# Kernel tuning notes

Hardware: AMD Instinct MI355X
Metric: run time of the kernel (lower is better)

Reference implementation:

```python
"""Two-layer hybrid decoder trunk: interleaved and parallel token mixers, macaron SwiGLU, memory cross-attention.

Inputs:  x (BATCH, SEQ, D_MODEL) float32, mem (BATCH, 256, D_MODEL) float32, and per-layer parameters
         stacked on a leading layer axis (even-layer / odd-layer mixer parameters on their own axes).
Output:  (BATCH, SEQ, D_MODEL) float32.

Layer l (all mixing causal):
  x += 1/2 * SwiGLU_1(RMSNorm(x))
  even l: x += W_out [ sliding-window GQA + sinks + ALiBi heads | stick-breaking heads ](RMSNorm(x) @ W_in)
  odd  l: x += W_out DilatedMixture_{(128,1),(512,4),(2048,16)}(RMSNorm(x) @ W_in)
  x += CrossAttn(RMSNorm(x), RMSNorm(mem))      (4 heads into 256 memory tokens)
  x += 1/2 * SwiGLU_2(RMSNorm(x))
"""
import jax, jax.numpy as jnp
from jax import lax
import numpy as np

D_MODEL = 1024
BATCH = 4
SEQ = 4096
DEPTH = 2

HEAD_DIM = 64
BLOCK = 128
A_Q_HEADS = 8
A_KV_HEADS = 2
A_GROUP = A_Q_HEADS // A_KV_HEADS
A_WINDOW = 128
B_HEADS = 8
C_HEADS = 16
C_PATTERNS = ((128, 1), (512, 4), (2048, 16))
MEM_LEN = 256
X_HEADS = 4
X_HEAD_DIM = D_MODEL // X_HEADS
D_FF = 2816
RMS_EPS = 1e-6

A_Q_W = A_Q_HEADS * HEAD_DIM
A_KV_W = A_KV_HEADS * HEAD_DIM
B_W = B_HEADS * HEAD_DIM
EVEN_IN = A_Q_W + 2 * A_KV_W + 3 * B_W
EVEN_MIX = A_Q_W + B_W
ODD_IN = 3 * C_HEADS * HEAD_DIM
ODD_MIX = C_HEADS * HEAD_DIM


def rms_norm(x, g):
    xf = x.astype(jnp.float32)
    y = xf * lax.rsqrt(jnp.mean(xf * xf, axis=-1, keepdims=True) + RMS_EPS)
    return (y * g.astype(jnp.float32)).astype(x.dtype)


def alibi_slopes(n_heads):
    return jnp.asarray(2.0 ** (-8.0 * np.arange(1, n_heads + 1) / n_heads), dtype=jnp.float32)


def swiglu_ffn(x, w_gu, w_down):
    gate, up = jnp.split(x @ w_gu, 2, axis=-1)
    return (jax.nn.silu(gate) * up) @ w_down


def banded_attention(q, k, v, slopes, max_dist, step, sinks=None):
    b, l, hkv, g, dh = q.shape
    nb = -(-l // BLOCK)
    lp = nb * BLOCK
    pad = lp - l
    qb = jnp.pad(q, ((0, 0), (0, pad), (0, 0), (0, 0), (0, 0))).reshape(b, nb, BLOCK, hkv, g, dh)
    kv_pad = ((0, 0), (BLOCK, pad), (0, 0), (0, 0))
    k = jnp.pad(k, kv_pad).reshape(b, nb + 1, BLOCK, hkv, dh)
    v = jnp.pad(v, kv_pad).reshape(b, nb + 1, BLOCK, hkv, dh)
    kb = jnp.concatenate([k[:, :-1], k[:, 1:]], axis=2)
    vb = jnp.concatenate([v[:, :-1], v[:, 1:]], axis=2)
    s = jnp.einsum('bnqhgd,bnkhd->bnhgqk', qb, kb).astype(jnp.float32) * (dh ** -0.5)
    dist = jnp.arange(BLOCK)[:, None] + BLOCK - jnp.arange(2 * BLOCK)[None, :]
    kpos = jnp.arange(nb)[:, None] * BLOCK - BLOCK + jnp.arange(2 * BLOCK)[None, :]
    valid = (dist >= 0) & (dist <= max_dist) & (kpos[:, None, :] >= 0)
    bias = -(slopes.astype(jnp.float32) * step)[:, :, None, None] * dist.astype(jnp.float32)
    s = jnp.where(valid[None, :, None, None], s + bias[None, None], -jnp.inf)
    m = jnp.max(s, axis=-1)
    if sinks is not None:
        sk = sinks.astype(jnp.float32)[..., None]
        m = jnp.maximum(m, sk)
    p = jnp.exp(s - m[..., None])
    denom = jnp.sum(p, axis=-1)
    if sinks is not None:
        denom = denom + jnp.exp(sk - m)
    o = jnp.einsum('bnhgqk,bnkhd->bnqhgd', (p / denom[..., None]).astype(v.dtype), vb)
    lse = m + jnp.log(denom)
    o = o.reshape(b, lp, hkv, g, dh)[:, :l]
    lse = jnp.moveaxis(lse, -1, 2).reshape(b, lp, hkv, g)[:, :l]
    return o, lse


def stick_breaking_attention(q, k, v):
    b, s, h, dh = q.shape
    nb = s // BLOCK
    qb = q.reshape(b, nb, BLOCK, h, dh).transpose(1, 0, 2, 3, 4)
    spos = jnp.arange(s)
    scale = dh ** -0.5

    def one_block(args):
        i, qi = args
        z = jnp.einsum('bqhd,bkhd->bhqk', qi, k).astype(jnp.float32) * scale
        tpos = i * BLOCK + jnp.arange(BLOCK)
        strict = spos[None, :] < tpos[:, None]
        log_keep = jnp.where(strict, jax.nn.log_sigmoid(-z), 0.0)
        log_after = lax.cumsum(log_keep, axis=3, reverse=True) - log_keep
        a = jnp.where(strict, jnp.exp(jax.nn.log_sigmoid(z) + log_after), 0.0)
        return jnp.einsum('bhqk,bkhd->bqhd', a.astype(v.dtype), v)

    o = lax.map(one_block, (jnp.arange(nb), qb))
    return o.transpose(1, 0, 2, 3, 4).reshape(b, s, h, dh)


def dilated_attention(q, k, v, slopes):
    b, s, h, dh = q.shape
    outs, lses = [], []
    for window, dil in C_PATTERNS:
        sp = -(-s // dil) * dil
        ls = sp // dil

        def strided(t):
            t = jnp.pad(t, ((0, 0), (0, sp - s), (0, 0), (0, 0)))
            return t.reshape(b, ls, dil, h, dh).transpose(0, 2, 1, 3, 4).reshape(b * dil, ls, h, dh)

        o, lse = banded_attention(strided(q)[:, :, :, None], strided(k), strided(v),
                                  slopes[:, None], window // dil, dil)
        o = o[:, :, :, 0].reshape(b, dil, ls, h, dh).transpose(0, 2, 1, 3, 4).reshape(b, sp, h, dh)[:, :s]
        lse = lse[..., 0].reshape(b, dil, ls, h).transpose(0, 2, 1, 3).reshape(b, sp, h)[:, :s]
        outs.append(o)
        lses.append(lse)
    w = jax.nn.softmax(jnp.stack(lses), axis=0)
    o = jnp.sum(w[..., None] * jnp.stack(outs).astype(jnp.float32), axis=0)
    return o.astype(q.dtype)


def even_mixer(h, w_in, q_gain, k_gain, sinks, w_out):
    b, s, _ = h.shape
    cuts = np.cumsum([A_Q_W, A_KV_W, A_KV_W, B_W, B_W]).tolist()
    qa, ka, va, qb, kb, vb = jnp.split(h @ w_in, cuts, axis=-1)
    qa = rms_norm(qa.reshape(b, s, A_KV_HEADS, A_GROUP, HEAD_DIM), q_gain)
    ka = rms_norm(ka.reshape(b, s, A_KV_HEADS, HEAD_DIM), k_gain)
    va = va.reshape(b, s, A_KV_HEADS, HEAD_DIM)
    slopes_a = alibi_slopes(A_Q_HEADS).reshape(A_KV_HEADS, A_GROUP)
    o_a, _ = banded_attention(qa, ka, va, slopes_a, A_WINDOW - 1, 1,
                              sinks.reshape(A_KV_HEADS, A_GROUP))
    o_b = stick_breaking_attention(qb.reshape(b, s, B_HEADS, HEAD_DIM),
                                   kb.reshape(b, s, B_HEADS, HEAD_DIM),
                                   vb.reshape(b, s, B_HEADS, HEAD_DIM))
    o = jnp.concatenate([o_a.reshape(b, s, A_Q_W), o_b.reshape(b, s, B_W)], axis=-1)
    return o @ w_out


def odd_mixer(h, w_in, q_gain, k_gain, w_out):
    b, s, _ = h.shape
    qkv = (h @ w_in).reshape(b, s, 3, C_HEADS, HEAD_DIM)
    q = rms_norm(qkv[:, :, 0], q_gain)
    k = rms_norm(qkv[:, :, 1], k_gain)
    o = dilated_attention(q, k, qkv[:, :, 2], alibi_slopes(C_HEADS))
    return o.reshape(b, s, ODD_MIX) @ w_out


def memory_cross_attention(h, m, w_q, w_kv, q_gain, k_gain, w_o):
    b, s, _ = h.shape
    q = rms_norm((h @ w_q).reshape(b, s, X_HEADS, X_HEAD_DIM), q_gain)
    kv = (m @ w_kv).reshape(b, m.shape[1], 2, X_HEADS, X_HEAD_DIM)
    k = rms_norm(kv[:, :, 0], k_gain)
    v = kv[:, :, 1]
    sc = jnp.einsum('bqhd,bkhd->bhqk', q, k).astype(jnp.float32) * (X_HEAD_DIM ** -0.5)
    p = jax.nn.softmax(sc, axis=-1).astype(v.dtype)
    o = jnp.einsum('bhqk,bkhd->bqhd', p, v).reshape(b, s, X_HEADS * X_HEAD_DIM)
    return o @ w_o


def setup_inputs(seed: int = 0) -> dict:
    key = jax.random.key(seed)
    k = jax.random.split(key, 25)
    n_even = (DEPTH + 1) // 2
    n_odd = DEPTH // 2
    f32 = jnp.float32

    def dense(kk, shape, fan_in):
        return jax.random.normal(kk, shape, f32) * (fan_in ** -0.5)

    def gain(kk, shape):
        return 1.0 + 0.02 * jax.random.normal(kk, shape, f32)

    return {
        'x': jax.random.normal(k[0], (BATCH, SEQ, D_MODEL), f32),
        'mem': jax.random.normal(k[1], (BATCH, MEM_LEN, D_MODEL), f32),
        'ffn1_norm': gain(k[2], (DEPTH, D_MODEL)),
        'ffn1_w_gu': dense(k[3], (DEPTH, D_MODEL, 2 * D_FF), D_MODEL),
        'ffn1_w_down': dense(k[4], (DEPTH, D_FF, D_MODEL), D_FF),
        'mix_norm': gain(k[5], (DEPTH, D_MODEL)),
        'ev_w_in': dense(k[6], (n_even, D_MODEL, EVEN_IN), D_MODEL),
        'ev_q_gain': gain(k[7], (n_even, HEAD_DIM)),
        'ev_k_gain': gain(k[8], (n_even, HEAD_DIM)),
        'ev_sinks': 0.5 * jax.random.normal(k[9], (n_even, A_Q_HEADS), f32),
        'ev_w_out': dense(k[10], (n_even, EVEN_MIX, D_MODEL), EVEN_MIX),
        'od_w_in': dense(k[11], (n_odd, D_MODEL, ODD_IN), D_MODEL),
        'od_q_gain': gain(k[12], (n_odd, HEAD_DIM)),
        'od_k_gain': gain(k[13], (n_odd, HEAD_DIM)),
        'od_w_out': dense(k[14], (n_odd, ODD_MIX, D_MODEL), ODD_MIX),
        'xa_norm': gain(k[15], (DEPTH, D_MODEL)),
        'xa_mem_norm': gain(k[16], (DEPTH, D_MODEL)),
        'xa_w_q': dense(k[17], (DEPTH, D_MODEL, X_HEADS * X_HEAD_DIM), D_MODEL),
        'xa_w_kv': dense(k[18], (DEPTH, D_MODEL, 2 * X_HEADS * X_HEAD_DIM), D_MODEL),
        'xa_q_gain': gain(k[19], (DEPTH, X_HEAD_DIM)),
        'xa_k_gain': gain(k[20], (DEPTH, X_HEAD_DIM)),
        'xa_w_o': dense(k[21], (DEPTH, X_HEADS * X_HEAD_DIM, D_MODEL), X_HEADS * X_HEAD_DIM),
        'ffn2_norm': gain(k[22], (DEPTH, D_MODEL)),
        'ffn2_w_gu': dense(k[23], (DEPTH, D_MODEL, 2 * D_FF), D_MODEL),
        'ffn2_w_down': dense(k[24], (DEPTH, D_FF, D_MODEL), D_FF),
    }


def reference(x, mem, ffn1_norm, ffn1_w_gu, ffn1_w_down, mix_norm,
              ev_w_in, ev_q_gain, ev_k_gain, ev_sinks, ev_w_out,
              od_w_in, od_q_gain, od_k_gain, od_w_out,
              xa_norm, xa_mem_norm, xa_w_q, xa_w_kv, xa_q_gain, xa_k_gain, xa_w_o,
              ffn2_norm, ffn2_w_gu, ffn2_w_down):
    for layer in range(DEPTH):
        x = x + 0.5 * swiglu_ffn(rms_norm(x, ffn1_norm[layer]), ffn1_w_gu[layer], ffn1_w_down[layer])
        h = rms_norm(x, mix_norm[layer])
        if layer % 2 == 0:
            j = layer // 2
            x = x + even_mixer(h, ev_w_in[j], ev_q_gain[j], ev_k_gain[j], ev_sinks[j], ev_w_out[j])
        else:
            j = layer // 2
            x = x + odd_mixer(h, od_w_in[j], od_q_gain[j], od_k_gain[j], od_w_out[j])
        x = x + memory_cross_attention(rms_norm(x, xa_norm[layer]), rms_norm(mem, xa_mem_norm[layer]),
                                       xa_w_q[layer], xa_w_kv[layer], xa_q_gain[layer],
                                       xa_k_gain[layer], xa_w_o[layer])
        x = x + 0.5 * swiglu_ffn(rms_norm(x, ffn2_norm[layer]), ffn2_w_gu[layer], ffn2_w_down[layer])
    return x
```

## Files before the change

### kernel.hip

```cpp
#include <hip/hip_runtime.h>
#include <hip/hip_cooperative_groups.h>
#include <cstdio>
#include <cstdint>
namespace cg = cooperative_groups;

#define DI __device__ __forceinline__
typedef unsigned short bf16_t;
typedef short bf16x8 __attribute__((ext_vector_type(8)));
typedef short s16x4 __attribute__((ext_vector_type(4)));
typedef float f32x16 __attribute__((ext_vector_type(16)));
typedef __bf16 bf2_t __attribute__((ext_vector_type(2)));
typedef float f2_t __attribute__((ext_vector_type(2)));
typedef short v4i16_t __attribute__((ext_vector_type(4)));
#define MFMA(a, b, c) __builtin_amdgcn_mfma_f32_32x32x16_bf16((a), (b), (c), 0, 0, 0)

constexpr int T = 16384, S = 4096, D = 1024, DFF = 2816, NGU = 5632;
constexpr float EPS = 1e-6f;
constexpr float LOG2E = 1.4426950408889634f;
constexpr float LN2 = 0.6931471805599453f;

constexpr size_t SZ_GU = (size_t)NGU * D * 2, SZ_DN = (size_t)D * DFF * 2, SZ_MM = (size_t)D * D * 2;
constexpr size_t OFF_GU1 = 0;
constexpr size_t OFF_DN1 = OFF_GU1 + 2 * SZ_GU;
constexpr size_t OFF_GU2 = OFF_DN1 + 2 * SZ_DN;
constexpr size_t OFF_DN2 = OFF_GU2 + 2 * SZ_GU;
constexpr size_t OFF_WQ = OFF_DN2 + 2 * SZ_DN;
constexpr size_t OFF_WKV = OFF_WQ + 2 * SZ_MM;
constexpr size_t OFF_WO = OFF_WKV + 4 * SZ_MM;
constexpr size_t OFF_EVIN = OFF_WO + 2 * SZ_MM;
constexpr size_t OFF_EVOUT = OFF_EVIN + (size_t)2304 * D * 2;
constexpr size_t OFF_ODIN = OFF_EVOUT + SZ_MM;
constexpr size_t OFF_ODOUT = OFF_ODIN + (size_t)3072 * D * 2;
constexpr size_t OFF_XB = OFF_ODOUT + SZ_MM;
constexpr size_t OFF_BIG = OFF_XB + (size_t)T * D * 2;
constexpr size_t OFF_MEMB = OFF_BIG + (size_t)T * 3072 * 2;
constexpr size_t OFF_KN = OFF_MEMB + SZ_MM;
constexpr size_t OFF_VT = OFF_KN + 2 * SZ_MM;
constexpr size_t OFF_SSQ = OFF_VT + 2 * SZ_MM;
constexpr size_t OFF_SSQM = OFF_SSQ + (size_t)9 * T * 4;
constexpr size_t OFF_KMAX = OFF_SSQM + 4096;
constexpr size_t OFF_BAR = OFF_KMAX + 256;
constexpr size_t OFF_KF = OFF_BAR + 16384;
constexpr size_t WS_NEED = OFF_KF + 2 * SZ_MM;

#ifndef PROBE_MASK
#define PROBE_MASK 0
#endif
#ifndef PROBE_GEMM
#define PROBE_GEMM 0
#endif
constexpr int NTHR = 512;
constexpr int NST = 4;
constexpr int STAGE_B = 32768;
constexpr int OPB = 16384;
constexpr int LDS_BYTES = 147456;

struct Params { const float* in[25]; float* out; char* ws; };

DI unsigned pk2(float a, float b) { f2_t v = {a, b}; bf2_t r = __builtin_convertvector(v, bf2_t); return __builtin_bit_cast(unsigned, r); }
typedef unsigned v4u_t __attribute__((ext_vector_type(4)));
DI __amdgpu_buffer_rsrc_t wt_rsrc(const void* base, size_t bytes) { return __builtin_amdgcn_make_buffer_rsrc((void*)base, (short)0, (int)bytes, 0x00020000); }
DI void st16_wt(__amdgpu_buffer_rsrc_t r, size_t byteoff, uint4 v) { const v4u_t x = {v.x, v.y, v.z, v.w}; __builtin_amdgcn_raw_buffer_store_b128(x, r, (unsigned)byteoff, 0, 16); }
DI void st16f_wt(__amdgpu_buffer_rsrc_t r, size_t byteoff, float4 v) { const v4u_t x = {__float_as_uint(v.x), __float_as_uint(v.y), __float_as_uint(v.z), __float_as_uint(v.w)}; __builtin_amdgcn_raw_buffer_store_b128(x, r, (unsigned)byteoff, 0, 16); }
DI float bflo(unsigned w) { return __uint_as_float(w << 16); }
DI float bfhi(unsigned w) { return __uint_as_float(w & 0xffff0000u); }
DI int otid() { int t = threadIdx.x; asm volatile("" : "+v"(t)); return t; }
DI int crow(int i, int h) { return (i & 3) + 8 * (i >> 2) + 4 * h; }
DI float fexp2(float x) { return __builtin_amdgcn_exp2f(x); }
DI float flog2(float x) { return __builtin_amdgcn_logf(x); }

struct WJob { const float* src; bf16_t* dst; const float* gain; int K, N, gu; };

DI int wjob_tiles(int j) {
    if (j < 14) {
        const int kind = j >> 1;
        switch (kind) {
            case 0: case 2: return 16 * 88;
            case 1: case 3: return 44 * 16;
            case 4: return 256;
            case 5: return 512;
            default: return 256;
        }
    }
    if (j == 14) return 16 * 36;
    if (j == 16) return 16 * 48;
    return 256;
}

DI WJob get_wjob(const Params& P, int j) {
    WJob w; w.gain = nullptr; w.gu = 0;
    bf16_t* wsb = (bf16_t*)P.ws;
    if (j < 14) {
        const int kind = j >> 1, l = j & 1;
        switch (kind) {
            case 0: w.src = P.in[3] + (size_t)l * D * NGU; w.dst = (bf16_t*)(P.ws + OFF_GU1 + l * SZ_GU); w.gain = P.in[2] + l * D; w.K = D; w.N = NGU; w.gu = 1; break;
            case 1: w.src = P.in[4] + (size_t)l * DFF * D; w.dst = (bf16_t*)(P.ws + OFF_DN1 + l * SZ_DN); w.K = DFF; w.N = D; w.gu = 2; break;
            case 2: w.src = P.in[23] + (size_t)l * D * NGU; w.dst = (bf16_t*)(P.ws + OFF_GU2 + l * SZ_GU); w.gain = P.in[22] + l * D; w.K = D; w.N = NGU; w.gu = 1; break;
            case 3: w.src = P.in[24] + (size_t)l * DFF * D; w.dst = (bf16_t*)(P.ws + OFF_DN2 + l * SZ_DN); w.K = DFF; w.N = D; w.gu = 2; break;
            case 4: w.src = P.in[17] + (size_t)l * D * D; w.dst = (bf16_t*)(P.ws + OFF_WQ + l * SZ_MM); w.gain = P.in[15] + l * D; w.K = D; w.N = D; w.gu = 2; break;
            case 5: w.src = P.in[18] + (size_t)l * D * 2048; w.dst = (bf16_t*)(P.ws + OFF_WKV + l * 2 * SZ_MM); w.gain = P.in[16] + l * D; w.K = D; w.N = 2048; break;
            default: w.src = P.in[21] + (size_t)l * D * D; w.dst = (bf16_t*)(P.ws + OFF_WO + l * SZ_MM); w.K = D; w.N = D; w.gu = 2; break;
        }
    } else if (j == 14) { w.src = P.in[6]; w.dst = (bf16_t*)(P.ws + OFF_EVIN); w.gain = P.in[5]; w.K = D; w.N = 2304; w.gu = 3; }
    else if (j == 15) { w.src = P.in[10]; w.dst = (bf16_t*)(P.ws + OFF_EVOUT); w.K = D; w.N = D; w.gu = 2; }
    else if (j == 16) { w.src = P.in[11]; w.dst = (bf16_t*)(P.ws + OFF_ODIN); w.gain = P.in[5] + D; w.K = D; w.N = 3072; w.gu = 2; }
    else { w.src = P.in[14]; w.dst = (bf16_t*)(P.ws + OFF_ODOUT); w.K = D; w.N = D; w.gu = 2; }
    (void)wsb;
    return w;
}

DI void wconv_tile(const WJob& w, int t, float* sm, int tid, bool act) {
    const int ntn = w.N >> 6; const int tk = t / ntn, tn = t - tk * ntn;
    if (act) {
#pragma unroll
        for (int p = 0; p < 4; ++p) {
            const int kr = p * 16 + (tid >> 4);
            typedef float f32x4nt __attribute__((ext_vector_type(4)));
            const f32x4nt v = __builtin_nontemporal_load((const f32x4nt*)(w.src + (size_t)(tk * 64 + kr) * w.N + tn * 64 + (tid & 15) * 4));
            const float g = w.gain ? w.gain[tk * 64 + kr] : 1.f;
            float* sp = sm + kr * 65 + (tid & 15) * 4;
            sp[0] = v[0] * g; sp[1] = v[1] * g; sp[2] = v[2] * g; sp[3] = v[3] * g;
        }
    }
    __syncthreads();
    if (act) {
        const int n = tid >> 2, kq = tid & 3; const int ng = tn * 64 + n;
        int drow = ng;
        if (w.gu == 1) drow = ng < DFF ? ((ng >> 7) * 256 + (ng & 127)) : (((ng - DFF) >> 7) * 256 + 128 + ((ng - DFF) & 127));
        else if (w.gu >= 2) {
            int a = ng;
            if (w.gu == 3) a = ng < 512 ? ng : ng < 768 ? ng + 512 : ng < 1280 ? ng - 256 : ng;
            drow = (a & ~255) + (((a >> 5) & 1) << 7) + (((a >> 6) & 3) << 5) + (a & 31);
        }
        unsigned o[8];
#pragma unroll
        for (int e = 0; e < 8; ++e) o[e] = pk2(sm[(kq * 16 + 2 * e) * 65 + n], sm[(kq * 16 + 2 * e + 1) * 65 + n]);
        uint4* dp = (uint4*)(w.dst + (size_t)drow * w.K + tk * 64 + kq * 16);
        dp[0] = make_uint4(o[0], o[1], o[2], o[3]); dp[1] = make_uint4(o[4], o[5], o[6], o[7]);
    }
    __syncthreads();
}

DI float wave_sum(float v) {
    v += __shfl_xor(v, 1); v += __shfl_xor(v, 2); v += __shfl_xor(v, 4); v += __shfl_xor(v, 8); v += __shfl_xor(v, 16); v += __shfl_xor(v, 32);
    return v;
}

DI void rowconv(const float* src, bf16_t* dst, float* ssq, int row, int lane) {
    const float* xr = src + (size_t)row * D;
    float ss = 0.f;
#pragma unroll
    for (int p = 0; p < 4; ++p) {
        const float4 v = *(const float4*)(xr + p * 256 + lane * 4);
        ss += v.x * v.x + v.y * v.y + v.z * v.z + v.w * v.w;
        *(uint2*)(dst + (size_t)row * D + p * 256 + lane * 4) = make_uint2(pk2(v.x, v.y), pk2(v.z, v.w));
    }
    ss = wave_sum(ss);
    if (lane == 0) ssq[row] = ss;
}

DI void phase0(const Params& P, char* smem) {
    const int tid = otid(), lane = tid & 63, wid = tid >> 6;
    float* ssq = (float*)(P.ws + OFF_SSQ);
    for (int i = blockIdx.x * NTHR + tid; i < 8 * T; i += gridDim.x * NTHR) ssq[T + i] = 0.f;
    if (blockIdx.x == 0 && tid < 32) ((unsigned*)(P.ws + OFF_KMAX))[tid] = 0u;
    constexpr int NW = 12352 / 2, NX = T / 8, NM = 1024 / 8;
    for (int u = blockIdx.x; u < NW + NX + NM; u += gridDim.x) {
        if (u < NW) {
            const int half = tid >> 8;
            int t = 2 * u + half, j = 0;
            for (; j < 17; ++j) { const int c = wjob_tiles(j); if (t < c) break; t -= c; }
            const WJob w = get_wjob(P, j);
            wconv_tile(w, t, (float*)smem + half * (64 * 65), tid & 255, true);
        } else if (u < NW + NX) {
            rowconv(P.in[0], (bf16_t*)(P.ws + OFF_XB), ssq, (u - NW) * 8 + wid, lane);
        } else {
            rowconv(P.in[1], (bf16_t*)(P.ws + OFF_MEMB), (float*)(P.ws + OFF_SSQM), (u - NW - NX) * 8 + wid, lane);
        }
    }
}

struct GJob {
    const bf16_t* A; const bf16_t* W;
    int lda, ksplit, kextra, K, ntm, ntn, mode;
    const float* rs;
    bf16_t* O; int ldo;
    const float* xin; float* xout; bf16_t* xb; float* ssq_out; float alpha;
    const float* qg; const float* kg; int qn_end, kn_end;
    bf16_t* vt;
};

typedef __attribute__((address_space(3))) unsigned* ldsu_t;
typedef const __attribute__((address_space(1))) unsigned* glbu_t;
DI void glds16(const bf16_t* g, char* l) { __builtin_amdgcn_global_load_lds((glbu_t)(const void*)g, (ldsu_t)(void*)l, 16, 0, 0); }

DI void gemm_tile(const GJob& J, int t, char* smem, bool dry) {
    const int tid = otid(), lane = tid & 63, wid = tid >> 6, wr = wid >> 2, wc = wid & 3;
    const int r = lane & 31, h = lane >> 5;
    int tm, tn;
    { const int gsz = 32 * J.ntn; const int g = t / gsz; const int rem = t - g * gsz; const int rows = min(32, J.ntm - g * 32); tn = rem / rows; tm = g * 32 + (rem - tn * rows); }
    const int lrow = wid * 16 + (lane >> 2);
    const int csw = ((lane & 3) ^ ((lane >> 4) & 3)) * 8;
    const bf16_t* Ag = J.A + (size_t)(tm * 256 + lrow) * J.lda + csw;
    const bf16_t* Wg = J.W + (size_t)(tn * 256 + lrow) * J.K + csw;
    const size_t astr = (size_t)128 * J.lda, wstr = (size_t)128 * J.K;
    char* lb = smem + tid * 16;
    const int nk = J.K >> 5;
#define GLDS(kt, buf) do { const int k0_ = (kt) * 32; const int ka_ = k0_ + (k0_ >= J.ksplit ? J.kextra : 0); char* l_ = lb + (buf) * STAGE_B; \
// ... 386 lines not shown
            PG8_WAIT_V(6); PG8_BAR; PG8_MMA(1, 1, At, B1); PG8_BAR;
            PG8_LDB(B0, 1, 0); PG8_SCHED; PG8_LDA(At, 1, 0); PG8_STAGE(PG8_SA(0, 1), a2 + hstepA, voffA);
            PG8_WAIT_L(8); PG8_BAR; PG8_WAIT_L(0); PG8_MMA(0, 0, At, B0); PG8_BAR; PG8_SCHED;
            PG8_LDB(B1, 1, 1); PG8_STAGE(PG8_SB(1, 0), b3, voffB);
            PG8_BAR; PG8_WAIT_L(0); PG8_MMA(0, 1, At, B1); PG8_BAR;
            PG8_LDA(At, 1, 1); PG8_STAGE(PG8_SA(1, 0), a3, voffA);
            PG8_BAR; PG8_WAIT_L(0); PG8_MMA(1, 0, At, B0); PG8_BAR; PG8_SCHED;
            PG8_STAGE(PG8_SB(1, 1), b3 + hstepB, voffB);
            PG8_WAIT_V(6); PG8_BAR; PG8_MMA(1, 1, At, B1); PG8_BAR;
            }
        }
        if constexpr (ALIGN_EPI) { if (wr == 0) PG8_BAR; }
        if constexpr (!Epi::AFTER_DRAIN) { E(acc, cur, wr, wc, fr, fq); S.done(cur); }
        if (!has_next) break;
#pragma unroll
        for (int a = 0; a < 2; ++a)
#pragma unroll
            for (int b = 0; b < 2; ++b)
#pragma unroll
                for (int m = 0; m < 4; ++m)
#pragma unroll
                    for (int n = 0; n < 2; ++n) acc[a][b][m][n] = (f32x4){0.f, 0.f, 0.f, 0.f};
        cur = nxt; cA = nA; cB = nB; ++ui;
        if constexpr (ALIGN_EPI) { if (wr == 1) PG8_BAR; }
    }
    PG8_WAIT_V(0);
    if constexpr (!ALIGN_EPI) { if (wr == 0) PG8_BAR; }
    PG8_BAR;
    if constexpr (Epi::AFTER_DRAIN) { E.fused(acc, cur, wr, wc, fr, fq, lds, wid, lane); S.done(cur); }
#undef PG8_SA
#undef PG8_SB
#undef PG8_STAGE
#undef PG8_LDA
#undef PG8_LDB
#undef PG8_MMA
#undef PG8_WAIT_V
#undef PG8_WAIT_L
#undef PG8_BAR
#undef PG8_SCHED
}
}

#define KV_DECL uint4 rk0, rk1, rk2, rk3, rv0, rv1, rv2, rv3
#define KV_LOAD(kb_, dil_) do { const int kk_ = lane >> 3; \
    const bf16_t* p0_ = qkv + (rowb + min(max((kb_) + (dil_) * kk_, 0), S - 1)) * ld + (lane & 7) * 8; \
    const bf16_t* p1_ = qkv + (rowb + min(max((kb_) + (dil_) * (kk_ + 8), 0), S - 1)) * ld + (lane & 7) * 8; \
    const bf16_t* p2_ = qkv + (rowb + min(max((kb_) + (dil_) * (kk_ + 16), 0), S - 1)) * ld + (lane & 7) * 8; \
    const bf16_t* p3_ = qkv + (rowb + min(max((kb_) + (dil_) * (kk_ + 24), 0), S - 1)) * ld + (lane & 7) * 8; \
    rk0 = *(const uint4*)(p0_ + kcol); rk1 = *(const uint4*)(p1_ + kcol); rk2 = *(const uint4*)(p2_ + kcol); rk3 = *(const uint4*)(p3_ + kcol); \
    rv0 = *(const uint4*)(p0_ + vcol); rv1 = *(const uint4*)(p1_ + vcol); rv2 = *(const uint4*)(p2_ + vcol); rv3 = *(const uint4*)(p3_ + vcol); } while (0)
#define KV_STORE() do { char* wp_ = vl + (lane >> 3) * 144 + (lane & 7) * 16; \
    *(uint4*)(wp_) = rk0; *(uint4*)(wp_ + 8 * 144) = rk1; *(uint4*)(wp_ + 16 * 144) = rk2; *(uint4*)(wp_ + 24 * 144) = rk3; \
    *(uint4*)(wp_ + 4608) = rv0; *(uint4*)(wp_ + 4608 + 8 * 144) = rv1; *(uint4*)(wp_ + 4608 + 16 * 144) = rv2; *(uint4*)(wp_ + 4608 + 24 * 144) = rv3; } while (0)

DI bf16x8 v_frag(const char* vbase, int s, int dt) {
    typedef __attribute__((address_space(3))) v4i16_t* lp_t;
    const char* a = vbase + s * (16 * 144) + dt * 64;
    const s16x4 lo = __builtin_bit_cast(s16x4, __builtin_amdgcn_ds_read_tr16_b64_v4i16((lp_t)(a)));
    const s16x4 hi = __builtin_bit_cast(s16x4, __builtin_amdgcn_ds_read_tr16_b64_v4i16((lp_t)(a + 8 * 144)));
    return __builtin_shufflevector(lo, hi, 0, 1, 2, 3, 4, 5, 6, 7);
}

template <int OFF> DI bf16x8 pack8v(const f32x16& p) {
    typedef unsigned u32x4 __attribute__((ext_vector_type(4)));
    u32x4 w; w[0] = pk2(p[OFF + 0], p[OFF + 1]); w[1] = pk2(p[OFF + 2], p[OFF + 3]); w[2] = pk2(p[OFF + 4], p[OFF + 5]); w[3] = pk2(p[OFF + 6], p[OFF + 7]);
    return __builtin_bit_cast(bf16x8, w);
}

DI void win_attn_wave(bf16_t* qkv, int ld, int b, int qcol, int kcol, int vcol, int tq0, int qstride,
                      float slope2, float m_init, float l_init, int pat, char* vl, int lane, bool dry,
                      int nq = 32, float* st = nullptr, int tloc0 = 0, int tlstride = 0, int stage = 0) {
    const int r = lane & 31, h = lane >> 5;
    const size_t rowb = (size_t)b * S;
    const int tq = tq0 + qstride * r;
    bf16x8 qf[4];
    {
        const bf16_t* qp = qkv + (rowb + min(tq, S - 1)) * ld + qcol + h * 32;
#pragma unroll
        for (int ks = 0; ks < 4; ++ks) qf[ks] = *(const bf16x8*)(qp + ks * 8);
    }
    f32x16 o0, o1;
#pragma unroll
    for (int i = 0; i < 16; ++i) { o0[i] = 0.f; o1[i] = 0.f; }
    float m = m_init, l = (h == 0) ? l_init : 0.f;
    const float sc2 = 0.125f * LOG2E;
    const int i16 = lane & 15;
    const char* vbase = vl + 4608 + (4 * h + (i16 >> 2)) * 144 + (16 * ((lane >> 4) & 1) + 4 * (i16 & 3)) * 2;
    const char* kfp = vl + r * 144 + h * 64;
    KV_DECL;
    for (int pi = 0; pi < 1; ++pi) {
        int dil, W, kfirst; const int nt = 5;
        if (pat < 0) { dil = 1; W = 127; kfirst = tq0 - 128; }
        else if (pat == 0) { dil = 1; W = 128; kfirst = tq0 - 128; }
        else if (pat == 1) { dil = 4; W = 512; kfirst = tq0 - 512; }
        else { dil = 16; W = 2048; kfirst = tq0 - 2048; }
        const int step = 32 * dil;
        int t0 = 0;
        { const int need = -kfirst - 31 * dil; if (need > 0) t0 = (need + step - 1) / step; }
        if (t0 >= nt) continue;
        KV_LOAD(kfirst + t0 * step, dil);
        for (int tile = t0; tile < nt; ++tile) {
            const int kb = kfirst + tile * step;
            KV_STORE();
            asm volatile("" ::: "memory");
            if (tile + 1 < nt) KV_LOAD(kb + step, dil);
            f32x16 s;
#pragma unroll
            for (int i = 0; i < 16; ++i) s[i] = 0.f;
#pragma unroll
            for (int ks = 0; ks < 4; ++ks) s = MFMA(*(const bf16x8*)(kfp + ks * 16), qf[ks], s);
            f32x16 sv; float mloc = -INFINITY;
            const int d0 = tq - kb - 4 * h * dil;
            const float b0 = -slope2 * (float)d0, b1 = slope2 * (float)dil;
            if (tile >= 1 && tile <= 3 && kb >= 0) {
#pragma unroll
                for (int i = 0; i < 16; ++i) {
                    sv[i] = __builtin_fmaf(s[i], sc2, __builtin_fmaf(b1, (float)crow(i, 0), b0));
                    mloc = fmaxf(mloc, sv[i]);
                }
            } else {
                const unsigned wlim = (unsigned)min(W, tq);
#pragma unroll
                for (int i = 0; i < 16; ++i) {
                    const int diff = d0 - dil * crow(i, 0);
                    const float sb = __builtin_fmaf(s[i], sc2, __builtin_fmaf(b1, (float)crow(i, 0), b0));
                    sv[i] = ((unsigned)diff <= wlim) ? sb : -INFINITY;
                    mloc = fmaxf(mloc, sv[i]);
                }
            }
            mloc = fmaxf(mloc, __shfl_xor(mloc, 32));
            const float mn = fmaxf(m, mloc);
            if (__builtin_amdgcn_ballot_w64(mn > m + 8.f) != 0) {
                const float alpha = fexp2(m - mn);
                l *= alpha;
#pragma unroll
                for (int i = 0; i < 16; ++i) { o0[i] *= alpha; o1[i] *= alpha; }
                m = mn;
            }
            float ps = 0.f;
#pragma unroll
            for (int i = 0; i < 16; ++i) { sv[i] = fexp2(sv[i] - m); ps += sv[i]; }
            l += ps;
            const bf16x8 p0 = pack8v<0>(sv), p1 = pack8v<8>(sv);
            o0 = MFMA(v_frag(vbase, 0, 0), p0, o0);
            o0 = MFMA(v_frag(vbase, 1, 0), p1, o0);
            o1 = MFMA(v_frag(vbase, 0, 1), p0, o1);
            o1 = MFMA(v_frag(vbase, 1, 1), p1, o1);
            asm volatile("" ::: "memory");
        }
    }
    float lt = l + __shfl_xor(l, 32);
    if (st) {
        const bool act = r < nq;
        float* sp = st + (tloc0 + tlstride * r) * 68;
        if (act) {
            if (stage > 0) {
                const float ms = sp[64], ls = sp[65];
                const float mn = fmaxf(ms, m);
                const float as = fexp2(ms - mn), aw = fexp2(m - mn);
                lt = ls * as + lt * aw; m = mn;
#pragma unroll
                for (int g = 0; g < 4; ++g) {
                    const float4 a = *(const float4*)(sp + 8 * g + 4 * h), c = *(const float4*)(sp + 32 + 8 * g + 4 * h);
                    o0[4 * g] = a.x * as + o0[4 * g] * aw; o0[4 * g + 1] = a.y * as + o0[4 * g + 1] * aw; o0[4 * g + 2] = a.z * as + o0[4 * g + 2] * aw; o0[4 * g + 3] = a.w * as + o0[4 * g + 3] * aw;
                    o1[4 * g] = c.x * as + o1[4 * g] * aw; o1[4 * g + 1] = c.y * as + o1[4 * g + 1] * aw; o1[4 * g + 2] = c.z * as + o1[4 * g + 2] * aw; o1[4 * g + 3] = c.w * as + o1[4 * g + 3] * aw;
                }
            }
            if (stage < 2) {
                if (h == 0) { sp[64] = m; sp[65] = lt; }
#pragma unroll
                for (int g = 0; g < 4; ++g) {
                    *(float4*)(sp + 8 * g + 4 * h) = make_float4(o0[4 * g], o0[4 * g + 1], o0[4 * g + 2], o0[4 * g + 3]);
                    *(float4*)(sp + 32 + 8 * g + 4 * h) = make_float4(o1[4 * g], o1[4 * g + 1], o1[4 * g + 2], o1[4 * g + 3]);
                }
            }
        }
        if (stage < 2 || !act) return;
    }
    const float inv = 1.f / lt;
    if (dry) { if (o0[0] + o1[0] + lt == 12345.678f) qkv[0] = 1; return; }
    bf16_t* op = qkv + (rowb + tq) * ld + qcol + 4 * h;
#pragma unroll
    for (int g = 0; g < 4; ++g) {
        *(uint2*)(op + 8 * g) = make_uint2(pk2(o0[4 * g] * inv, o0[4 * g + 1] * inv), pk2(o0[4 * g + 2] * inv, o0[4 * g + 3] * inv));
        *(uint2*)(op + 32 + 8 * g) = make_uint2(pk2(o1[4 * g] * inv, o1[4 * g + 1] * inv), pk2(o1[4 * g + 2] * inv, o1[4 * g + 3] * inv));
    }
}

DI void stick_wave(bf16_t* qkv, int ld, int b, int qcol, int kcol, int vcol, int qt, char* vl, int lane, bool dry) {
    const int r = lane & 31, h = lane >> 5;
    const size_t rowb = (size_t)b * S;
    const int tq = qt * 32 + r;
    bf16x8 qf[4];
    {
        const bf16_t* qp = qkv + (rowb + tq) * ld + qcol + h * 32;
#pragma unroll
        for (int ks = 0; ks < 4; ++ks) qf[ks] = *(const bf16x8*)(qp + ks * 8);
    }
    f32x16 o0, o1;
#pragma unroll
    for (int i = 0; i < 16; ++i) { o0[i] = 0.f; o1[i] = 0.f; }
    float R = 1.f;
    const int i16 = lane & 15;
    const char* vbase = vl + 4608 + (4 * h + (i16 >> 2)) * 144 + (16 * ((lane >> 4) & 1) + 4 * (i16 & 3)) * 2;
    const char* kfp = vl + r * 144 + h * 64;
    KV_DECL;
    KV_LOAD(qt * 32, 1);
    for (int tile = qt; tile >= 0; --tile) {
        KV_STORE();
        asm volatile("" ::: "memory");
        if (tile > 0) KV_LOAD((tile - 1) * 32, 1);
        f32x16 s;
#pragma unroll
        for (int i = 0; i < 16; ++i) s[i] = 0.f;
#pragma unroll
        for (int ks = 0; ks < 4; ++ks) s = MFMA(*(const bf16x8*)(kfp + ks * 16), qf[ks], s);
        const bool diag = (tile == qt);
        f32x16 sg, kp;
#pragma unroll
        for (int i = 0; i < 16; ++i) {
            const float z2 = fminf(s[i] * (0.125f * LOG2E), 80.f);
            const float t = fexp2(z2);
            const float k = __builtin_amdgcn_rcpf(1.f + t);
            kp[i] = k; sg[i] = t * k;
        }
        if (diag) {
#pragma unroll
            for (int i = 0; i < 16; ++i) { const bool strict = crow(i, h) < r; kp[i] = strict ? kp[i] : 1.f; sg[i] = strict ? sg[i] : 0.f; }
        }
        float G[4], PG[4], both[4];
#pragma unroll
        for (int g = 0; g < 4; ++g) { G[g] = (kp[4 * g] * kp[4 * g + 1]) * (kp[4 * g + 2] * kp[4 * g + 3]); PG[g] = __shfl_xor(G[g], 32); both[g] = G[g] * PG[g]; }
        float Sx[4];
        Sx[3] = 1.f; Sx[2] = both[3]; Sx[1] = both[3] * both[2]; Sx[0] = Sx[1] * both[1];
        f32x16 a;
#pragma unroll
        for (int g = 0; g < 4; ++g) {
            float la = R * Sx[g] * (h == 0 ? PG[g] : 1.f);
#pragma unroll
            for (int j = 3; j >= 0; --j) {
                a[4 * g + j] = sg[4 * g + j] * la;
                la *= kp[4 * g + j];
            }
        }
        R *= Sx[0] * both[0];
        const bf16x8 p0 = pack8v<0>(a), p1 = pack8v<8>(a);
        o0 = MFMA(v_frag(vbase, 0, 0), p0, o0);
        o0 = MFMA(v_frag(vbase, 1, 0), p1, o0);
        o1 = MFMA(v_frag(vbase, 0, 1), p0, o1);
        o1 = MFMA(v_frag(vbase, 1, 1), p1, o1);
        asm volatile("" ::: "memory");
        if (__builtin_amdgcn_ballot_w64(R >= 1.17549435e-38f) == 0) break;
    }
    if (dry) { if (o0[0] + o1[0] == 12345.678f) qkv[0] = 1; return; }
    bf16_t* op = qkv + (rowb + tq) * ld + qcol + 4 * h;
#pragma unroll
    for (int g = 0; g < 4; ++g) {
        *(uint2*)(op + 8 * g) = make_uint2(pk2(o0[4 * g], o0[4 * g + 1]), pk2(o0[4 * g + 2], o0[4 * g + 3]));
        *(uint2*)(op + 32 + 8 * g) = make_uint2(pk2(o1[4 * g], o1[4 * g + 1]), pk2(o1[4 * g + 2], o1[4 * g + 3]));
    }
}

DI void attn_even_phase(const Params& P, char* smem, bool dry) {
    const int tid_ = otid(); const int lane = tid_ & 63, wid = tid_ >> 6;
    bf16_t* qkv = (bf16_t*)(P.ws + OFF_BIG);
    char* vl = smem + wid * 9216;
    for (int it = blockIdx.x * 8 + wid; it < 2048 + 4096; it += gridDim.x * 8) {
        if (it < 2048) {
            const int bh = it >> 6, p = it & 63; const int b = bh >> 3, head = bh & 7;
            stick_wave(qkv, 2304, b, 512 + head * 64, 1280 + head * 64, 1792 + head * 64, 127 - p, vl, lane, dry);
            stick_wave(qkv, 2304, b, 512 + head * 64, 1280 + head * 64, 1792 + head * 64, p, vl, lane, dry);
        } else {
            const int v = it - 2048; const int g = v & 3; const int qt = (v >> 2) & 127; const int rest = v >> 9; const int b = rest >> 1, kvh = rest & 1;
            const int head = kvh * 4 + g;
            const float slope = exp2f(-(float)(head + 1));
            const float sink = P.in[9][head];
            win_attn_wave(qkv, 2304, b, head * 64, 1024 + kvh * 64, 1152 + kvh * 64, qt * 32, 1, slope * LOG2E, sink * LOG2E, 1.f, -1, vl, lane, dry);
        }
    }
}

DI void attn_odd_phase(const Params& P, char* smem, bool dry) {
    const int tid_ = otid(); const int lane = tid_ & 63, wid = tid_ >> 6;
    bf16_t* qkv = (bf16_t*)(P.ws + OFF_BIG);
    char* vl = smem + wid * 9216;
    float* st = (float*)(smem + 8 * 9216);
    for (int it = blockIdx.x; it < 1024; it += gridDim.x) {
        const int span = it & 15, head = (it >> 4) & 15, b = it >> 8; const int t0 = span * 256;
        const float slope2 = exp2f(-0.5f * (float)(head + 1)) * LOG2E;
        const int qc = head * 64, kc = 1024 + head * 64, vc = 2048 + head * 64;
        __syncthreads();
        win_attn_wave(qkv, 3072, b, qc, kc, vc, t0 + 32 * wid, 1, slope2, -1e30f, 0.f, 0, vl, lane, dry, 32, st, 32 * wid, 1, 0);
        __syncthreads();
        { const int r4 = wid >> 1, hf = wid & 1;
          win_attn_wave(qkv, 3072, b, qc, kc, vc, t0 + r4 + 128 * hf, 4, slope2, -1e30f, 0.f, 1, vl, lane, dry, 32, st, r4 + 128 * hf, 4, 1); }
        __syncthreads();
#pragma unroll 1
        for (int k = 0; k < 2; ++k) {
            const int r16 = 2 * wid + k;
            win_attn_wave(qkv, 3072, b, qc, kc, vc, t0 + r16, 16, slope2, -1e30f, 0.f, 2, vl, lane, dry, 16, st, r16, 16, 2);
        }
    }
}

DI void xattn_wave(bf16_t* qb, const bf16_t* Kn, const bf16_t* VT, const float* qg, float kmax2, int b, int head, int tok0, char* ql, int lane, bool dry) {
    const int r = lane & 31, h = lane >> 5;
    const size_t token = (size_t)b * S + tok0 + r;
    bf16_t* qp = qb + token * D + head * 256 + h * 128;
    float ss = 0.f;
#pragma unroll
    for (int ks = 0; ks < 16; ++ks) {
        const uint4 v = *(const uint4*)(qp + ks * 8);
        const unsigned w[4] = {v.x, v.y, v.z, v.w};
#pragma unroll
        for (int e = 0; e < 4; ++e) { const float a = bflo(w[e]), c = bfhi(w[e]); ss += a * a + c * c; }
    }
    ss += __shfl_xor(ss, 32);
    const float inv = __builtin_amdgcn_rsqf(ss * (1.f / 256.f) + EPS);
    float qq2 = 0.f;
#pragma unroll
    for (int ks = 0; ks < 16; ++ks) {
        const uint4 v = *(const uint4*)(qp + ks * 8);
        const float4 g0 = *(const float4*)(qg + h * 128 + ks * 8), g1 = *(const float4*)(qg + h * 128 + ks * 8 + 4);
        uint4 o;
        o.x = pk2(bflo(v.x) * inv * g0.x, bfhi(v.x) * inv * g0.y); o.y = pk2(bflo(v.y) * inv * g0.z, bfhi(v.y) * inv * g0.w);
        o.z = pk2(bflo(v.z) * inv * g1.x, bfhi(v.z) * inv * g1.y); o.w = pk2(bflo(v.w) * inv * g1.z, bfhi(v.w) * inv * g1.w);
        qq2 += bflo(o.x) * bflo(o.x) + bfhi(o.x) * bfhi(o.x) + bflo(o.y) * bflo(o.y) + bfhi(o.y) * bfhi(o.y)
             + bflo(o.z) * bflo(o.z) + bfhi(o.z) * bfhi(o.z) + bflo(o.w) * bflo(o.w) + bfhi(o.w) * bfhi(o.w);
        *(uint4*)(ql + (ks * 64 + lane) * 16) = o;
    }
    qq2 += __shfl_xor(qq2, 32);
    asm volatile("" ::: "memory");
    const float sc2 = 0.0625f * LOG2E;
    const bf16_t* kp0 = Kn + ((size_t)(b * 4 + head) * 8 * 16 * 64 + lane) * 8;
    const float m = __builtin_amdgcn_sqrtf(qq2 * kmax2) * 1.001f;
    float l = 0.f;
    bf16x8 pf[8][2];
    bf16x8 kc[16], kn[16];
#pragma unroll
    for (int ks = 0; ks < 16; ++ks) kc[ks] = *(const bf16x8*)(kp0 + ks * 512);
#pragma unroll
    for (int tile = 0; tile < 8; ++tile) {
        if (tile < 7) {
#pragma unroll
            for (int ks = 0; ks < 16; ++ks) kn[ks] = *(const bf16x8*)(kp0 + (size_t)(tile + 1) * 16 * 512 + ks * 512);
        }
        f32x16 s, s_b;
#pragma unroll
        for (int i = 0; i < 16; ++i) { s[i] = 0.f; s_b[i] = 0.f; }
#pragma unroll
        for (int ks = 0; ks < 16; ks += 2) {
            const bf16x8 qf0 = *(const bf16x8*)(ql + (ks * 64 + lane) * 16);
            const bf16x8 qf1 = *(const bf16x8*)(ql + ((ks + 1) * 64 + lane) * 16);
            s = MFMA(kc[ks], qf0, s);
            s_b = MFMA(kc[ks + 1], qf1, s_b);
        }
#pragma unroll
        for (int i = 0; i < 16; ++i) s[i] += s_b[i];
#pragma unroll
        for (int i = 0; i < 16; ++i) { s[i] = fexp2((s[i] - m) * sc2); l += s[i]; }
        pf[tile][0] = pack8v<0>(s); pf[tile][1] = pack8v<8>(s);
#pragma unroll
        for (int ks = 0; ks < 16; ++ks) kc[ks] = kn[ks];
    }
    l += __shfl_xor(l, 32);
    const float il = 1.f / l;
    bf16_t* op = qb + token * D + head * 256 + 4 * h;
    const bf16_t* vp0 = VT + (((size_t)(b * 4 + head) * 8 * 8 * 2 * 64) + lane) * 8;
    bf16x8 vc[16], vn[16];
#pragma unroll
    for (int e = 0; e < 16; ++e) vc[e] = *(const bf16x8*)(vp0 + e * 512);
#pragma unroll 1
    for (int dt = 0; dt < 8; ++dt) {
        const int dn = dt < 7 ? dt + 1 : 7;
#pragma unroll
        for (int e = 0; e < 16; ++e) vn[e] = *(const bf16x8*)(vp0 + (size_t)dn * 16 * 512 + e * 512);
        f32x16 o, o_b;
#pragma unroll
        for (int i = 0; i < 16; ++i) { o[i] = 0.f; o_b[i] = 0.f; }
#pragma unroll
        for (int tile = 0; tile < 8; ++tile) { o = MFMA(vc[tile * 2], pf[tile][0], o); o_b = MFMA(vc[tile * 2 + 1], pf[tile][1], o_b); }
#pragma unroll
        for (int i = 0; i < 16; ++i) o[i] += o_b[i];
#pragma unroll
        for (int g = 0; g < 4; ++g)
            if (dry) { if (o[4 * g] == 12345.678f) qb[0] = 1; } else *(uint2*)(op + dt * 32 + 8 * g) = make_uint2(pk2(o[4 * g] * il, o[4 * g + 1] * il), pk2(o[4 * g + 2] * il, o[4 * g + 3] * il));
#pragma unroll
        for (int e = 0; e < 16; ++e) vc[e] = vn[e];
    }
}

DI void xattn_block(bf16_t* qb, const bf16_t* KF, const bf16_t* VF, const float* qg, float kmax2, int b, int head, int qblk, char* smem, int lane, int wid) {
    const int r = lane & 31, h = lane >> 5;
    const size_t token = (size_t)b * S + qblk * 256 + wid * 32 + r;
    bf16_t* qp = qb + token * D + head * 256 + h * 128;
    const bf16_t* kbase = KF + (size_t)(b * 4 + head) * 8 * 8192;
    const bf16_t* vbase = VF + (size_t)(b * 4 + head) * 8 * 8192;
    const int pc0 = (2 * wid) * 512 + lane * 8, pc1 = pc0 + 512;
    char* ld0 = smem + (2 * wid) * 1024 + lane * 16;
#define XA_ISSUE(u_) do { const int u__ = (u_); const bf16_t* src_ = (u__ < 8) ? kbase + (size_t)u__ * 8192 : vbase + (size_t)(u__ - 8) * 8192; \
        char* dst_ = ld0 + (u__ & 3) * 16384; glds16(src_ + pc0, dst_); glds16(src_ + pc1, dst_ + 1024); } while (0)
    __syncthreads();
    XA_ISSUE(0); XA_ISSUE(1); XA_ISSUE(2);
    uint4 qraw[16];
    float ss = 0.f;
#pragma unroll
    for (int ks = 0; ks < 16; ++ks) {
        qraw[ks] = *(const uint4*)(qp + ks * 8);
        const uint4 v = qraw[ks];
        ss += bflo(v.x) * bflo(v.x) + bfhi(v.x) * bfhi(v.x) + bflo(v.y) * bflo(v.y) + bfhi(v.y) * bfhi(v.y)
            + bflo(v.z) * bflo(v.z) + bfhi(v.z) * bfhi(v.z) + bflo(v.w) * bflo(v.w) + bfhi(v.w) * bfhi(v.w);
    }
    ss += __shfl_xor(ss, 32);
    const float inv = __builtin_amdgcn_rsqf(ss * (1.f / 256.f) + EPS);
    float qq2 = 0.f;
    bf16x8 qf[16];
#pragma unroll
    for (int ks = 0; ks < 16; ++ks) {
        const uint4 v = qraw[ks];
        const float4 g0 = *(const float4*)(qg + h * 128 + ks * 8), g1 = *(const float4*)(qg + h * 128 + ks * 8 + 4);
        uint4 o;
        o.x = pk2(bflo(v.x) * inv * g0.x, bfhi(v.x) * inv * g0.y); o.y = pk2(bflo(v.y) * inv * g0.z, bfhi(v.y) * inv * g0.w);
        o.z = pk2(bflo(v.z) * inv * g1.x, bfhi(v.z) * inv * g1.y); o.w = pk2(bflo(v.w) * inv * g1.z, bfhi(v.w) * inv * g1.w);
        qq2 += bflo(o.x) * bflo(o.x) + bfhi(o.x) * bfhi(o.x) + bflo(o.y) * bflo(o.y) + bfhi(o.y) * bfhi(o.y)
             + bflo(o.z) * bflo(o.z) + bfhi(o.z) * bfhi(o.z) + bflo(o.w) * bflo(o.w) + bfhi(o.w) * bfhi(o.w);
        qf[ks] = __builtin_bit_cast(bf16x8, o);
    }
    qq2 += __shfl_xor(qq2, 32);
    const float sc2 = 0.0625f * LOG2E;
    const float m = __builtin_amdgcn_sqrtf(qq2 * kmax2) * 1.001f;
    float l = 0.f;
    bf16x8 pf[8][2];
    const char* fr0 = smem + lane * 16;
#pragma unroll
    for (int u = 0; u < 8; ++u) {
        asm volatile("s_waitcnt vmcnt(4)" ::: "memory");
        __builtin_amdgcn_s_barrier();
        XA_ISSUE(u + 3);
        const char* sl = fr0 + (u & 3) * 16384;
        f32x16 s, s_b;
#pragma unroll
        for (int i = 0; i < 16; ++i) { s[i] = 0.f; s_b[i] = 0.f; }
#pragma unroll
        for (int ks = 0; ks < 16; ks += 2) {
            s = MFMA(*(const bf16x8*)(sl + ks * 1024), qf[ks], s);
            s_b = MFMA(*(const bf16x8*)(sl + (ks + 1) * 1024), qf[ks + 1], s_b);
        }
#pragma unroll
        for (int i = 0; i < 16; ++i) { s[i] = fexp2((s[i] + s_b[i] - m) * sc2); l += s[i]; }
        pf[u][0] = pack8v<0>(s); pf[u][1] = pack8v<8>(s);
    }
    l += __shfl_xor(l, 32);
    const float il = 1.f / l;
// ... 251 lines not shown
```

Baseline: 1.844 ms.

## Store dilated-attention partial state as bf16 and double span per block

The odd-layer dilated mixture now processes 512-token spans per block instead of 256, halving the number of work items. Each wave handles two sub-tiles per stage, and the last stage runs 32 query rows instead of 16. To fit the larger span in LDS, the cross-stage partial outputs are stored as bf16 (144-byte rows) rather than fp32 (272-byte rows), with LDS size bumped slightly. This cuts per-item sync and setup overhead and LDS traffic, but loses some precision in the intermediate accumulators and halves available parallelism in this phase.

After: 1.829 ms. Within noise of the previous version (-0.8%).

```diff
diff --git a/kernel.hip b/kernel.hip
--- a/kernel.hip
+++ b/kernel.hip
@@ -53,7 +53,7 @@
 constexpr int NST = 4;
 constexpr int STAGE_B = 32768;
 constexpr int OPB = 16384;
-constexpr int LDS_BYTES = 147456;
+constexpr int LDS_BYTES = 147712;
 
 struct Params { const float* in[25]; float* out; char* ws; };
 
@@ -746,26 +746,26 @@
     float lt = l + __shfl_xor(l, 32);
     if (st) {
         const bool act = r < nq;
-        float* sp = st + (tloc0 + tlstride * r) * 68;
+        char* sp = (char*)st + (tloc0 + tlstride * r) * 144;
         if (act) {
             if (stage > 0) {
-                const float ms = sp[64], ls = sp[65];
+                const float ms = *(const float*)(sp + 128), ls = *(const float*)(sp + 132);
                 const float mn = fmaxf(ms, m);
                 const float as = fexp2(ms - mn), aw = fexp2(m - mn);
                 lt = ls * as + lt * aw; m = mn;
 #pragma unroll
                 for (int g = 0; g < 4; ++g) {
-                    const float4 a = *(const float4*)(sp + 8 * g + 4 * h), c = *(const float4*)(sp + 32 + 8 * g + 4 * h);
-                    o0[4 * g] = a.x * as + o0[4 * g] * aw; o0[4 * g + 1] = a.y * as + o0[4 * g + 1] * aw; o0[4 * g + 2] = a.z * as + o0[4 * g + 2] * aw; o0[4 * g + 3] = a.w * as + o0[4 * g + 3] * aw;
-                    o1[4 * g] = c.x * as + o1[4 * g] * aw; o1[4 * g + 1] = c.y * as + o1[4 * g + 1] * aw; o1[4 * g + 2] = c.z * as + o1[4 * g + 2] * aw; o1[4 * g + 3] = c.w * as + o1[4 * g + 3] * aw;
+                    const uint2 a = *(const uint2*)(sp + (8 * g + 4 * h) * 2), c = *(const uint2*)(sp + (32 + 8 * g + 4 * h) * 2);
+                    o0[4 * g] = bflo(a.x) * as + o0[4 * g] * aw; o0[4 * g + 1] = bfhi(a.x) * as + o0[4 * g + 1] * aw; o0[4 * g + 2] = bflo(a.y) * as + o0[4 * g + 2] * aw; o0[4 * g + 3] = bfhi(a.y) * as + o0[4 * g + 3] * aw;
+                    o1[4 * g] = bflo(c.x) * as + o1[4 * g] * aw; o1[4 * g + 1] = bfhi(c.x) * as + o1[4 * g + 1] * aw; o1[4 * g + 2] = bflo(c.y) * as + o1[4 * g + 2] * aw; o1[4 * g + 3] = bfhi(c.y) * as + o1[4 * g + 3] * aw;
                 }
             }
             if (stage < 2) {
-                if (h == 0) { sp[64] = m; sp[65] = lt; }
+                if (h == 0) { *(float*)(sp + 128) = m; *(float*)(sp + 132) = lt; }
 #pragma unroll
                 for (int g = 0; g < 4; ++g) {
-                    *(float4*)(sp + 8 * g + 4 * h) = make_float4(o0[4 * g], o0[4 * g + 1], o0[4 * g + 2], o0[4 * g + 3]);
-                    *(float4*)(sp + 32 + 8 * g + 4 * h) = make_float4(o1[4 * g], o1[4 * g + 1], o1[4 * g + 2], o1[4 * g + 3]);
+                    *(uint2*)(sp + (8 * g + 4 * h) * 2) = make_uint2(pk2(o0[4 * g], o0[4 * g + 1]), pk2(o0[4 * g + 2], o0[4 * g + 3]));
+                    *(uint2*)(sp + (32 + 8 * g + 4 * h) * 2) = make_uint2(pk2(o1[4 * g], o1[4 * g + 1]), pk2(o1[4 * g + 2], o1[4 * g + 3]));
                 }
             }
         }
@@ -879,20 +879,27 @@
     bf16_t* qkv = (bf16_t*)(P.ws + OFF_BIG);
     char* vl = smem + wid * 9216;
     float* st = (float*)(smem + 8 * 9216);
-    for (int it = blockIdx.x; it < 1024; it += gridDim.x) {
-        const int span = it & 15, head = (it >> 4) & 15, b = it >> 8; const int t0 = span * 256;
+    for (int it = blockIdx.x; it < 512; it += gridDim.x) {
+        const int span = it & 7, head = (it >> 3) & 15, b = it >> 7; const int t0 = span * 512;
         const float slope2 = exp2f(-0.5f * (float)(head + 1)) * LOG2E;
         const int qc = head * 64, kc = 1024 + head * 64, vc = 2048 + head * 64;
         __syncthreads();
-        win_attn_wave(qkv, 3072, b, qc, kc, vc, t0 + 32 * wid, 1, slope2, -1e30f, 0.f, 0, vl, lane, dry, 32, st, 32 * wid, 1, 0);
-        __syncthreads();
-        { const int r4 = wid >> 1, hf = wid & 1;
-          win_attn_wave(qkv, 3072, b, qc, kc, vc, t0 + r4 + 128 * hf, 4, slope2, -1e30f, 0.f, 1, vl, lane, dry, 32, st, r4 + 128 * hf, 4, 1); }
+#pragma unroll 1
+        for (int k = 0; k < 2; ++k) {
+            const int j = wid + 8 * k;
+            win_attn_wave(qkv, 3072, b, qc, kc, vc, t0 + 32 * j, 1, slope2, -1e30f, 0.f, 0, vl, lane, dry, 32, st, 32 * j, 1, 0);
+        }
         __syncthreads();
 #pragma unroll 1
         for (int k = 0; k < 2; ++k) {
-            const int r16 = 2 * wid + k;
-            win_attn_wave(qkv, 3072, b, qc, kc, vc, t0 + r16, 16, slope2, -1e30f, 0.f, 2, vl, lane, dry, 16, st, r16, 16, 2);
+            const int j = wid + 8 * k; const int r4 = j >> 2, q = j & 3;
+            win_attn_wave(qkv, 3072, b, qc, kc, vc, t0 + r4 + 128 * q, 4, slope2, -1e30f, 0.f, 1, vl, lane, dry, 32, st, r4 + 128 * q, 4, 1);
+        }
+        __syncthreads();
+#pragma unroll 1
+        for (int k = 0; k < 2; ++k) {
+            const int r16 = wid + 8 * k;
+            win_attn_wave(qkv, 3072, b, qc, kc, vc, t0 + r16, 16, slope2, -1e30f, 0.f, 2, vl, lane, dry, 32, st, r16, 16, 2);
         }
     }
 }
```
